# Performance work log

Measured on AMD Instinct MI355X. Metric: run time of the kernel, lower is better.

## Reference

```python
import math
import jax, jax.numpy as jnp
from jax import lax

D_MODEL = 1024
BATCH = 4
SEQ = 8192
DEPTH = 2

PLE_DIM = 256
N_EVEN = (DEPTH + 1) // 2
N_ODD = DEPTH // 2

DA_HEADS = 4
DA_HEAD_DIM = 64
DA_V_DIM = 2 * DA_HEAD_DIM
DA_QK_WIDTH = DA_HEADS * 2 * DA_HEAD_DIM
DA_WIDTH = DA_HEADS * DA_V_DIM

HG_HEADS = 4
HG_KDIM = 128
HG_VDIM = 128
HG_KWIDTH = HG_HEADS * HG_KDIM
HG_WIDTH = HG_HEADS * HG_VDIM
HG_CHUNK = 64

DL_HEADS = 16
DL_HEAD_DIM = D_MODEL // DL_HEADS
DL_PAIRS = ((128, 1), (512, 4), (2048, 16))

FFN_DIM = 4 * D_MODEL
ROPE_THETA = 500000.0
ROT_DIM = 64 // 4
ALPHA = (2 * DEPTH) ** 0.25
BETA = (8 * DEPTH) ** -0.25
LN_EPS = 1e-5
Q_BLOCK = 128


def layer_norm(x, g, b):
    xf = x.astype(jnp.float32)
    mu = jnp.mean(xf, -1, keepdims=True)
    var = jnp.mean(jnp.square(xf - mu), -1, keepdims=True)
    return ((xf - mu) * lax.rsqrt(var + LN_EPS) * g + b).astype(x.dtype)


def rms_norm(x, g):
    xf = x.astype(jnp.float32)
    return (xf * lax.rsqrt(jnp.mean(xf * xf, -1, keepdims=True) + LN_EPS) * g).astype(x.dtype)


def rope_tables(seq):
    inv = ROPE_THETA ** (-jnp.arange(0, ROT_DIM, 2, dtype=jnp.float32) / ROT_DIM)
    ang = jnp.arange(seq, dtype=jnp.float32)[:, None] * inv[None, :]
    return jnp.cos(ang), jnp.sin(ang)


def partial_rope(x, cos, sin):
    half = ROT_DIM // 2
    x1, x2, xp = x[..., :half], x[..., half:ROT_DIM], x[..., ROT_DIM:]
    c, s = cos.astype(x.dtype), sin.astype(x.dtype)
    return jnp.concatenate([x1 * c - x2 * s, x1 * s + x2 * c, xp], axis=-1)


def diff_attention(qa, ka, va, lam_params, sub_g, lam_init, cos, sin):
    B, S = qa.shape[:2]
    q = partial_rope(qa.transpose(0, 2, 3, 1, 4), cos, sin) * (DA_HEAD_DIM ** -0.5)
    k = partial_rope(ka.transpose(0, 2, 3, 1, 4), cos, sin)
    v = va.transpose(0, 2, 1, 3)
    lp = lam_params.astype(jnp.float32)
    lam = jnp.exp(jnp.sum(lp[0] * lp[1])) - jnp.exp(jnp.sum(lp[2] * lp[3])) + lam_init
    nb = S // Q_BLOCK
    qb = q.reshape(B, DA_HEADS, 2, nb, Q_BLOCK, DA_HEAD_DIM).transpose(3, 0, 1, 2, 4, 5)
    kpos = jnp.arange(S)

    def block(args):
        qi, i = args
        s = jnp.einsum('bhcqd,bhckd->bhcqk', qi, k).astype(jnp.float32)
        qpos = i * Q_BLOCK + jnp.arange(Q_BLOCK)
        s = jnp.where(kpos[None, :] <= qpos[:, None], s, -jnp.inf)
        pr = jax.nn.softmax(s, axis=-1)
        a = pr[:, :, 0] - lam * pr[:, :, 1]
        return jnp.einsum('bhqk,bhkd->bhqd', a.astype(v.dtype), v)

    o = lax.map(block, (qb, jnp.arange(nb)))
    o = o.transpose(1, 2, 0, 3, 4).reshape(B, DA_HEADS, S, DA_V_DIM)
    o = rms_norm(o, sub_g) * (1.0 - lam_init)
    return o.transpose(0, 2, 1, 3).reshape(B, S, DA_WIDTH)


def hgrn2(hq, hf, hi, hg, lb, out_g):
    B, S, H, dk = hq.shape
    dv = hi.shape[-1]
    f32 = jnp.float32
    q = jax.nn.silu(hq.astype(f32))
    f = lb + (1.0 - lb) * jax.nn.sigmoid(hf.astype(f32))
    kk = 1.0 - f
    logf = jnp.log(f)
    C = HG_CHUNK
    n = S // C

    def chunks(t):
        return t.reshape(B, n, C, H, t.shape[-1]).transpose(1, 0, 3, 2, 4)

    qc, kc, lc, vc = chunks(q), chunks(kk), chunks(logf), chunks(hi.astype(f32))
    b = jnp.cumsum(lc, axis=-2)
    b_last = b[..., C - 1:C, :]
    b_mid = b[..., C // 2 - 1:C // 2, :]
    a = jnp.einsum('nbhtk,nbhsk->nbhts', qc * jnp.exp(b - b_mid), kc * jnp.exp(b_mid - b))
    a = jnp.where(jnp.tril(jnp.ones((C, C), bool)), a, 0.0)
    o_intra = jnp.einsum('nbhts,nbhsv->nbhtv', a, vc)
    q_out = qc * jnp.exp(b)
    k_st = kc * jnp.exp(b_last - b)
    decay = jnp.exp(b_last[..., 0, :])

    def step(state, xs):
        qo, ks, vv, dc = xs
        o_inter = jnp.einsum('bhtk,bhkv->bhtv', qo, state)
        state = dc[..., None] * state + jnp.einsum('bhsk,bhsv->bhkv', ks, vv)
        return state, o_inter

    s0 = jnp.zeros((B, H, dk, dv), f32)
    _, o_inter = lax.scan(step, s0, (q_out, k_st, vc, decay))
    o = (o_intra + o_inter).transpose(1, 0, 3, 2, 4).reshape(B, S, H, dv)
    o = rms_norm(o, out_g) * jax.nn.silu(hg.astype(f32))
    return o.reshape(B, S, H * dv).astype(hi.dtype)


def even_mixer(x, w_in, w_out, lam_params, sub_g, lb, hg_g, lam_init, cos, sin):
    B, S, _ = x.shape
    h = x @ w_in
    sizes = (DA_QK_WIDTH, DA_QK_WIDTH, DA_WIDTH, HG_KWIDTH, HG_KWIDTH, HG_WIDTH, HG_WIDTH)
    cuts = [sum(sizes[:i + 1]) for i in range(len(sizes) - 1)]
    qa, ka, va, hq, hf, hi, hg = jnp.split(h, cuts, axis=-1)
    o_a = diff_attention(qa.reshape(B, S, DA_HEADS, 2, DA_HEAD_DIM),
                         ka.reshape(B, S, DA_HEADS, 2, DA_HEAD_DIM),
                         va.reshape(B, S, DA_HEADS, DA_V_DIM),
                         lam_params, sub_g, lam_init, cos, sin)
    o_b = hgrn2(hq.reshape(B, S, HG_HEADS, HG_KDIM), hf.reshape(B, S, HG_HEADS, HG_KDIM),
                hi.reshape(B, S, HG_HEADS, HG_VDIM), hg.reshape(B, S, HG_HEADS, HG_VDIM),
                lb.reshape(HG_HEADS, HG_KDIM), hg_g)
    return jnp.concatenate([o_a.astype(x.dtype), o_b.astype(x.dtype)], axis=-1) @ w_out


def dilated_branch(q, k, v, dil, span):
    B, H, S, hd = q.shape
    L = S // dil

    def to_res(t):
        return t.reshape(B, H, L, dil, hd).transpose(0, 1, 3, 2, 4)

    blk = span
    nb = -(-L // blk)
    pad = nb * blk - L

    def padl(t, front):
        return jnp.pad(t, ((0, 0), (0, 0), (0, 0), (front, pad), (0, 0)))

    qp = padl(to_res(q), 0).reshape(B, H, dil, nb, blk, hd)
    kp = padl(to_res(k), blk).reshape(B, H, dil, nb + 1, blk, hd)
    vp = padl(to_res(v), blk).reshape(B, H, dil, nb + 1, blk, hd)
    kw = jnp.concatenate([kp[:, :, :, :-1], kp[:, :, :, 1:]], axis=-2)
    vw = jnp.concatenate([vp[:, :, :, :-1], vp[:, :, :, 1:]], axis=-2)
    s = jnp.einsum('bhrnqd,bhrnkd->bhrnqk', qp, kw).astype(jnp.float32)
    a_idx = jnp.arange(blk)[:, None]
    c_idx = jnp.arange(2 * blk)[None, :]
    dist = blk + a_idx - c_idx
    key_idx = (jnp.arange(nb)[:, None, None] - 1) * blk + c_idx[None]
    valid = (dist >= 0)[None] & (dist <= span)[None] & (key_idx >= 0)
    s = jnp.where(valid, s, -jnp.inf)
    m = jnp.max(s, axis=-1, keepdims=True)
    e = jnp.exp(s - m)
    den = jnp.sum(e, axis=-1)
    o = jnp.einsum('bhrnqk,bhrnkd->bhrnqd', e.astype(v.dtype), vw) / den[..., None].astype(v.dtype)
    lse = m[..., 0] + jnp.log(den)
    o = o.reshape(B, H, dil, nb * blk, hd)[:, :, :, :L].transpose(0, 1, 3, 2, 4).reshape(B, H, S, hd)
    lse = lse.reshape(B, H, dil, nb * blk)[..., :L].transpose(0, 1, 3, 2).reshape(B, H, S)
    return o, lse


def odd_mixer(x, w_in, w_out, cos, sin):
    B, S, D = x.shape
    q, k, v = jnp.split(x @ w_in, 3, axis=-1)

    def heads(t):
        return t.reshape(B, S, DL_HEADS, DL_HEAD_DIM).transpose(0, 2, 1, 3)

    q = partial_rope(heads(q), cos, sin) * (DL_HEAD_DIM ** -0.5)
    k = partial_rope(heads(k), cos, sin)
    v = heads(v)
    outs, lses = [], []
    for (w, d) in DL_PAIRS:
        o, lse = dilated_branch(q, k, v, d, w // d)
        outs.append(o)
        lses.append(lse)
    wts = jax.nn.softmax(jnp.stack(lses, axis=0), axis=0)
    o = jnp.einsum('gbhs,gbhsd->bhsd', wts.astype(v.dtype), jnp.stack(outs, axis=0))
    return o.transpose(0, 2, 1, 3).reshape(B, S, D) @ w_out


def setup_inputs(seed: int = 0) -> dict:
    key = jax.random.key(seed)
    ks = jax.random.split(key, 20)
    f32 = jnp.float32

    def nrm(k, shape, s):
        return jax.random.normal(k, shape, f32) * s

    def gain(k, shape):
        return 1.0 + 0.02 * jax.random.normal(k, shape, f32)

    even_in = 2 * DA_QK_WIDTH + DA_WIDTH + 2 * HG_KWIDTH + 2 * HG_WIDTH
    return {
        "x": nrm(ks[0], (BATCH, SEQ, D_MODEL), 1.0),
        "p": nrm(ks[1], (DEPTH, BATCH, SEQ, PLE_DIM), 1.0),
        "ev_w_in": nrm(ks[2], (N_EVEN, D_MODEL, even_in), D_MODEL ** -0.5),
        "ev_w_out": nrm(ks[3], (N_EVEN, DA_WIDTH + HG_WIDTH, D_MODEL), BETA * (DA_WIDTH + HG_WIDTH) ** -0.5),
        "da_lambda": nrm(ks[4], (N_EVEN, 4, DA_HEAD_DIM), 0.1),
        "da_subln_g": gain(ks[5], (N_EVEN, DA_V_DIM)),
        "hg_lb_logits": nrm(ks[6], (N_EVEN + 1, HG_KWIDTH), 0.1),
        "hg_norm_g": gain(ks[7], (N_EVEN, HG_VDIM)),
        "od_w_in": nrm(ks[8], (N_ODD, D_MODEL, 3 * D_MODEL), D_MODEL ** -0.5),
        "od_w_out": nrm(ks[9], (N_ODD, D_MODEL, D_MODEL), BETA * D_MODEL ** -0.5),
        "ln1_g": gain(ks[10], (DEPTH, D_MODEL)),
        "ln1_b": nrm(ks[11], (DEPTH, D_MODEL), 0.02),
        "ffn_w1": nrm(ks[12], (DEPTH, D_MODEL, FFN_DIM), D_MODEL ** -0.5),
        "ffn_w2": nrm(ks[13], (DEPTH, FFN_DIM, D_MODEL), BETA * FFN_DIM ** -0.5),
        "ln2_g": gain(ks[14], (DEPTH, D_MODEL)),
        "ln2_b": nrm(ks[15], (DEPTH, D_MODEL), 0.02),
        "ple_w_proj": nrm(ks[16], (DEPTH, PLE_DIM, D_MODEL), PLE_DIM ** -0.5),
        "ple_w_gate": nrm(ks[17], (DEPTH, D_MODEL, D_MODEL), D_MODEL ** -0.5),
        "ple_norm_g": gain(ks[18], (DEPTH, D_MODEL)),
    }


def reference(x, p, ev_w_in, ev_w_out, da_lambda, da_subln_g, hg_lb_logits, hg_norm_g,
              od_w_in, od_w_out, ln1_g, ln1_b, ffn_w1, ffn_w2, ln2_g, ln2_b,
              ple_w_proj, ple_w_gate, ple_norm_g):
    S = x.shape[1]
    cos, sin = rope_tables(S)
    lb_all = jnp.cumsum(jax.nn.softmax(hg_lb_logits.astype(jnp.float32), axis=0), axis=0)
    for l in range(DEPTH):
        j = l // 2
        if l % 2 == 0:
            lam_init = 0.8 - 0.6 * math.exp(-0.3 * l)
            mix = even_mixer(x, ev_w_in[j], ev_w_out[j], da_lambda[j], da_subln_g[j],
                             lb_all[j], hg_norm_g[j], lam_init, cos, sin)
        else:
            mix = odd_mixer(x, od_w_in[j], od_w_out[j], cos, sin)
        x = layer_norm(ALPHA * x + mix, ln1_g[l], ln1_b[l])
        hdn = jnp.square(jax.nn.relu(x @ ffn_w1[l]))
        x = layer_norm(ALPHA * x + hdn @ ffn_w2[l], ln2_g[l], ln2_b[l])
        e = rms_norm(p[l] @ ple_w_proj[l], ple_norm_g[l])
        x = x + jax.nn.sigmoid(x @ ple_w_gate[l]) * e
    return x
```

## Files before the change

### kernel.hip

```cpp
#include <hip/hip_runtime.h>
#include <hip/hip_cooperative_groups.h>
#include <cstdio>
#include <cstdint>
namespace cg = cooperative_groups;
namespace pg8 {
#define PG8_LAS __attribute__((address_space(3)))
typedef unsigned short bf16_t;
typedef short bf16x8 __attribute__((ext_vector_type(8)));
typedef float f32x4 __attribute__((ext_vector_type(4)));
typedef unsigned u32x4 __attribute__((ext_vector_type(4)));
constexpr int BM = 256, BK = 64, HALF = 128, HTB = HALF * BK * 2  , STAGE_BYTES = 8 * HTB, NXCD = 8, WGM = 8;

__host__ __device__ __forceinline__ int lds_byte(int r, int c) { const int st = (r >> 4) * 2 + (c >> 5), rr = r & 15, cc = c & 31, ob = rr * 64 + cc * 2; return st * 1024 + (ob ^ (((ob >> 9) & 1) << 5)); }
__host__ __device__ __forceinline__ void stage_rc(int b, int& R, int& C) { const int st = b / 1024, sb = b % 1024, swz = sb ^ (((sb >> 9) & 1) << 5); R = (st >> 1) * 16 + swz / 64; C = (st & 1) * 32 + (swz % 64) / 2; }
__host__ __device__ __forceinline__ int perm32(int rho) { const int n = rho >> 4, i = rho & 15; return 8 * (i >> 2) + 4 * n + (i & 3); }

struct Unit { int pm, pn; };
struct Gemm { const bf16_t* A; const bf16_t* Bt; int M, N, K; };

struct StaticOrder {
    int nM, nN, nwg, G, c;
    __host__ __device__ void init(int M, int N, int G_, int c_) { nM = M / BM; nN = N / BM; nwg = nM * nN; G = G_; c = c_; }
    __host__ __device__ bool next(int i, Unit& u) const {
        const long L = (long)i * G + c; if (L >= nwg) return false;
// ... 185 lines not shown
        const float sc = (colt < scale_cols) ? QSCALE : 1.f;
#pragma unroll
        for (int ai = 0; ai < 2; ++ai)
#pragma unroll
            for (int m = 0; m < 4; ++m) { bf16_t* rowp = O + (size_t)(row0 + ai * HALF + m * 16) * ldc + col0;
#pragma unroll
                for (int bj = 0; bj < 2; ++bj) { f32x4 v0 = acc[ai][bj][m][0], v1 = acc[ai][bj][m][1];
                    if (act == 1) {
#pragma unroll
                        for (int e = 0; e < 4; ++e) { float a = fmaxf(v0[e], 0.f), b = fmaxf(v1[e], 0.f); v0[e] = a * a; v1[e] = b * b; } }
                    v0 = v0 * sc; v1 = v1 * sc; u32x4 w; w.x = cvt_pk_bf16(v0[0], v0[1]); w.y = cvt_pk_bf16(v0[2], v0[3]); w.z = cvt_pk_bf16(v1[0], v1[1]); w.w = cvt_pk_bf16(v1[2], v1[3]);
                    *(u32x4*)(rowp + bj * HALF) = w; } }
    }
};
struct EpiResid {
    static constexpr bool PERM = false, AFTER_DRAIN = false;
    const bf16_t* xinb; bf16_t* outb; const float* st_in; const float* g; const float* b; float* st_out;
    __device__ __forceinline__ void operator()(f32x4 (&acc)[2][2][4][2], const Unit& u, int wr, int wc, int fr, int fq) const {
        typedef unsigned u32x2v __attribute__((ext_vector_type(2)));
        { int ln_; asm volatile("v_mbcnt_lo_u32_b32 %0, -1, 0\n\tv_mbcnt_hi_u32_b32 %0, -1, %0" : "=v"(ln_)); fr = ln_ & 15; fq = ln_ >> 4; }
        const int lane = fq * 16 + fr;
        const int col0 = u.pn * BM + wc * 32 + 4 * fq;
        f32x4 gv[2][2], bv[2][2];
        if (st_in) {
#pragma unroll
            for (int bj = 0; bj < 2; ++bj)
#pragma unroll
                for (int n = 0; n < 2; ++n) { gv[bj][n] = *(const f32x4*)(g + col0 + bj * HALF + n * 16); bv[bj][n] = *(const f32x4*)(b + col0 + bj * HALF + n * 16); } }
#pragma unroll
        for (int ai = 0; ai < 2; ++ai) {
            const int rowa = u.pm * BM + ai * HALF + wr * 64 + fr;
            float mu[4], rstd[4];
            u32x2v xw[4][2][2];
#pragma unroll
            for (int m = 0; m < 4; ++m)
#pragma unroll
                for (int bj = 0; bj < 2; ++bj)
#pragma unroll
                    for (int n = 0; n < 2; ++n) xw[m][bj][n] = *(const u32x2v*)(xinb + (size_t)(rowa + m * 16) * 1024 + col0 + bj * HALF + n * 16);
#pragma unroll
            for (int m = 0; m < 4; ++m) { mu[m] = 0.f; rstd[m] = 1.f;
                if (st_in) { const f32x2 sv = *(const f32x2*)(st_in + 2 * (rowa + m * 16)); mu[m] = sv.x * (1.f / 1024.f); rstd[m] = __builtin_amdgcn_rsqf(sv.y * (1.f / 1024.f) - mu[m] * mu[m] + 1e-5f); } }
#pragma unroll
            for (int m = 0; m < 4; ++m) { const int row = rowa + m * 16; const size_t off = (size_t)row * 1024 + col0;
                float s1 = 0.f, s2 = 0.f;
#pragma unroll
                for (int bj = 0; bj < 2; ++bj)
#pragma unroll
                    for (int n = 0; n < 2; ++n) { const size_t o2 = off + bj * HALF + n * 16;
                        const u32x2v w0 = xw[m][bj][n]; f32x4 x1 = {__uint_as_float(w0.x << 16), __uint_as_float(w0.x & 0xffff0000u), __uint_as_float(w0.y << 16), __uint_as_float(w0.y & 0xffff0000u)};
                        if (st_in) x1 = (x1 - mu[m]) * rstd[m] * gv[bj][n] + bv[bj][n];
                        const f32x4 y = x1 * 1.4142135623730951f + acc[ai][bj][m][n];
                        u32x2v w; w.x = cvt_pk_bf16(y[0], y[1]); w.y = cvt_pk_bf16(y[2], y[3]); *(u32x2v*)(outb + o2) = w;
                        s1 += (y[0] + y[1]) + (y[2] + y[3]); s2 += (y[0] * y[0] + y[1] * y[1]) + (y[2] * y[2] + y[3] * y[3]); }
                s1 += shx(s1, 16, lane); s1 += shx(s1, 32, lane); s2 += shx(s2, 16, lane); s2 += shx(s2, 32, lane);
                if (fq == 0) { atomicAdd(st_out + 2 * row, s1); atomicAdd(st_out + 2 * row + 1, s2); } }
            asm volatile("" ::: "memory");
        }
    }
};
struct EpiE {
    static constexpr bool PERM = true, AFTER_DRAIN = false;
    bf16_t* O; float* rowss;
    __device__ __forceinline__ void operator()(f32x4 (&acc)[2][2][4][2], const Unit& u, int wr, int wc, int fr, int fq) const {
        { int ln_; asm volatile("v_mbcnt_lo_u32_b32 %0, -1, 0\n\tv_mbcnt_hi_u32_b32 %0, -1, %0" : "=v"(ln_)); fr = ln_ & 15; fq = ln_ >> 4; }
        const int row0 = u.pm * BM + wr * 64 + fr; const int col0 = u.pn * BM + wc * 32 + 8 * fq; const int lane = fq * 16 + fr;
#pragma unroll
        for (int ai = 0; ai < 2; ++ai)
#pragma unroll
            for (int m = 0; m < 4; ++m) { const int row = row0 + ai * HALF + m * 16; bf16_t* rowp = O + (size_t)row * 1024 + col0; float ss = 0.f;
#pragma unroll
                for (int bj = 0; bj < 2; ++bj) { const f32x4 v0 = acc[ai][bj][m][0], v1 = acc[ai][bj][m][1];
                    ss += (v0[0] * v0[0] + v0[1] * v0[1]) + (v0[2] * v0[2] + v0[3] * v0[3]) + (v1[0] * v1[0] + v1[1] * v1[1]) + (v1[2] * v1[2] + v1[3] * v1[3]);
                    u32x4 w; w.x = cvt_pk_bf16(v0[0], v0[1]); w.y = cvt_pk_bf16(v0[2], v0[3]); w.z = cvt_pk_bf16(v1[0], v1[1]); w.w = cvt_pk_bf16(v1[2], v1[3]);
                    *(u32x4*)(rowp + bj * HALF) = w; }
                ss += shx(ss, 16, lane); ss += shx(ss, 32, lane);
                if (fq == 0) atomicAdd(rowss + row, ss); }
    }
};
struct EpiGate {
    static constexpr bool PERM = false, AFTER_DRAIN = false;
    float* x; const bf16_t* yb; const float* st; const float* g2; const float* b2; const float* c1; const float* c2; const bf16_t* E; const float* rowss; const float* gp; bf16_t* xb;
    __device__ __forceinline__ void operator()(f32x4 (&acc)[2][2][4][2], const Unit& u, int wr, int wc, int fr, int fq) const {
        typedef unsigned u32x2v __attribute__((ext_vector_type(2)));
        { int ln_; asm volatile("v_mbcnt_lo_u32_b32 %0, -1, 0\n\tv_mbcnt_hi_u32_b32 %0, -1, %0" : "=v"(ln_)); fr = ln_ & 15; fq = ln_ >> 4; }
        const int col0 = u.pn * BM + wc * 32 + 4 * fq;
#pragma unroll
        for (int ai = 0; ai < 2; ++ai)
#pragma unroll
        for (int mp = 0; mp < 2; ++mp) {
            const int rowa = u.pm * BM + ai * HALF + wr * 64 + mp * 32 + fr;
            const bf16_t* ybp = yb + (size_t)rowa * 1024 + col0; const bf16_t* ep = E + (size_t)rowa * 1024 + col0;
            u32x2v yw[2][2][2], ew[2][2][2]; float mu[2], rstd[2], rs[2];
#pragma unroll
            for (int m = 0; m < 2; ++m)
#pragma unroll
                for (int bj = 0; bj < 2; ++bj)
#pragma unroll
                    for (int n = 0; n < 2; ++n) { const int o2 = m * 16 * 1024 + bj * HALF + n * 16; yw[m][bj][n] = *(const u32x2v*)(ybp + o2); ew[m][bj][n] = *(const u32x2v*)(ep + o2); }
#pragma unroll
            for (int m = 0; m < 2; ++m) { const int row = rowa + m * 16; const f32x2 sv = *(const f32x2*)(st + 2 * row); rs[m] = rowss[row]; mu[m] = sv.x; rstd[m] = sv.y; }
#pragma unroll
            for (int m = 0; m < 2; ++m) { rs[m] = __builtin_amdgcn_rsqf(rs[m] * (1.0f / 1024.0f) + 1e-5f); mu[m] *= (1.f / 1024.f); rstd[m] = __builtin_amdgcn_rsqf(rstd[m] * (1.f / 1024.f) - mu[m] * mu[m] + 1e-5f); }
#pragma unroll
            for (int bj = 0; bj < 2; ++bj)
#pragma unroll
                for (int n = 0; n < 2; ++n) { const int c = col0 + bj * HALF + n * 16;
                    const f32x4 gv = *(const f32x4*)(gp + c), g2v = *(const f32x4*)(g2 + c), b2v = *(const f32x4*)(b2 + c), c1v = *(const f32x4*)(c1 + c), c2v = *(const f32x4*)(c2 + c);
#pragma unroll
                    for (int m = 0; m < 2; ++m) { const size_t o2 = (size_t)(rowa + m * 16) * 1024 + c;
                        const u32x2v w0 = yw[m][bj][n], ev = ew[m][bj][n];
                        const f32x4 yv = {__uint_as_float(w0.x << 16), __uint_as_float(w0.x & 0xffff0000u), __uint_as_float(w0.y << 16), __uint_as_float(w0.y & 0xffff0000u)};
                        const f32x4 ef = {__uint_as_float(ev.x << 16), __uint_as_float(ev.x & 0xffff0000u), __uint_as_float(ev.y << 16), __uint_as_float(ev.y & 0xffff0000u)};
                        const f32x4 xv = (yv - mu[m]) * rstd[m] * g2v + b2v;
                        const f32x4 a = (acc[ai][bj][2 * mp + m][n] - mu[m] * c1v) * rstd[m] + c2v; f32x4 o;
#pragma unroll
                        for (int e = 0; e < 4; ++e) o[e] = xv[e] + ef[e] * rs[m] * gv[e] * __builtin_amdgcn_rcpf(1.f + __expf(-a[e]));
                        if (x) *(f32x4*)(x + o2) = o;
                        if (xb) { u32x2v w; w.x = cvt_pk_bf16(o[0], o[1]); w.y = cvt_pk_bf16(o[2], o[3]); *(u32x2v*)(xb + o2) = w; } } }
            asm volatile("" ::: "memory");
        }
    }
};
}
#define PG8_SP2 true
#define PG8_ALIGN true
#include <hip/hip_bf16.h>
#include <cmath>
namespace attn_body {
using bf16=__hip_bfloat16;
using bf16x8=__attribute__((ext_vector_type(8)))short;
using s16x4=__attribute__((ext_vector_type(4)))short;
using f32x16=__attribute__((ext_vector_type(16)))float;
using u32x4=__attribute__((ext_vector_type(4)))unsigned;
// ... 372 lines not shown
        o[4] = bflo(a0.z) - lam * bflo(a1.z); o[5] = bfhi(a0.z) - lam * bfhi(a1.z); o[6] = bflo(a0.w) - lam * bflo(a1.w); o[7] = bfhi(a0.w) - lam * bfhi(a1.w);
        float ss = 0.f;
#pragma unroll
        for (int e = 0; e < 8; ++e) ss += o[e] * o[e];
        ss += shx(ss, 1, lane); ss += shx(ss, 2, lane); ss += shx(ss, 4, lane); ss += shx(ss, 8, lane);
        const float rs = 1.f / sqrtf(ss * (1.f / 128.f) + LN_EPS);
        v4u w; w.x = pk2(o[0] * rs * gv[0], o[1] * rs * gv[1]); w.y = pk2(o[2] * rs * gv[2], o[3] * rs * gv[3]); w.z = pk2(o[4] * rs * gv[4], o[5] * rs * gv[5]); w.w = pk2(o[6] * rs * gv[6], o[7] * rs * gv[7]);
        *(v4u*)(MIX + (size_t)m * 1024 + h * 128 + d0) = w;
    }
}
namespace hg {
constexpr int P_QA = 272, P_QO = 264, P_TR = 320;
constexpr int O_QA = 0, O_KA = O_QA + 64 * P_QA, O_QO = O_KA + 64 * P_QA, O_KST = O_QO + 64 * P_QO, O_V = O_KST + 64 * P_TR, O_OST = O_V + 64 * P_TR, O_TOT = O_OST + 64 * 132 * 4, O_DEC = O_TOT + 2048, O_END = O_DEC + 512;
static_assert(O_END <= 131072, "hgrn lds");
template <bool OUT>
__device__ __forceinline__ void item(LAS unsigned char* L, const u16* __restrict__ H, int it, const float* __restrict__ lbv, float* Send, float* Drun, const float* __restrict__ outg, u16* MIX, const int tid) {
    const int  lane = tid & 63, w = __builtin_amdgcn_readfirstlane(tid >> 6), r = lane & 31, h = lane >> 5;
    const int tt = w & 1, vt = w >> 1;
    const int bh = it >> 4, run = it & 15, b = bh >> 2, hh = bh & 3;
    const int kd = tid & 127, seg = tid >> 7;
    const size_t row0 = (size_t)b * 8192 + (size_t)run * 512;
    const float lb = lbv[hh * 128 + kd];
    LAS float* TOT = (LAS float*)(L + O_TOT); LAS float* DEC = (LAS float*)(L + O_DEC); LAS float* OST = (LAS float*)(L + O_OST);
    f32x16 S[4];
#pragma unroll
    for (int k = 0; k < 4; ++k) S[k] = f32x16{};
    if (OUT) {
        for (int rp = 0; rp < run; ++rp) { const int ip = bh * 16 + rp;
#pragma unroll
            for (int k = 0; k < 4; ++k)
#pragma unroll
                for (int i = 0; i < 16; ++i) S[k][i] = Drun[ip * 128 + 32 * k + crow(i, h)] * S[k][i] + Send[((((size_t)ip * 4 + vt) * 4 + k) * 16 + i) * 64 + lane];
        }
    }
    float bsum = 0.f;
    u16 nf[16], nq[16]; v4u nv[2];
#define HG_ISSUE(rowc_) do { _Pragma("unroll") for (int i = 0; i < 16; ++i) { const u16* p = H + ((rowc_) + seg * 16 + i) * NIN0 + hh * 128 + kd; nf[i] = p[2048]; if (OUT) nq[i] = p[1536]; } \
        _Pragma("unroll") for (int n = 0; n < 2; ++n) { const int id = tid + 512 * n, t = id >> 4, c = id & 15; nv[n] = *(const v4u*)(H + ((rowc_) + t) * NIN0 + 2560 + hh * 128 + c * 8); } } while (0)
    HG_ISSUE(row0);
    for (int ch = 0; ch < 8; ++ch) {
        const size_t rowc = row0 + ch * 64;
        float fg[16], cs[16], hq[16];
#pragma unroll
        for (int i = 0; i < 16; ++i) { fg[i] = bf2f(nf[i]); if (OUT) hq[i] = bf2f(nq[i]); }
#pragma unroll
        for (int n = 0; n < 2; ++n) { const int id = tid + 512 * n, t = id >> 4, c = id & 15; *(LAS v4u*)(L + O_V + t * P_TR + c * 16) = nv[n]; }
        if (ch + 1 < 8) HG_ISSUE(rowc + 64);
        float runs = 0.f;
// ... 61 lines not shown
                for (int e = 0; e < 4; ++e) { const float g0 = bflo(gw_[e]), g1 = bfhi(gw_[e]); const int c = 8 * j + 2 * e;
                    const float y0 = o[c] * rs * outg[c8 * 16 + c] * (g0 * __builtin_amdgcn_rcpf(1.f + __expf(-g0))), y1 = o[c + 1] * rs * outg[c8 * 16 + c + 1] * (g1 * __builtin_amdgcn_rcpf(1.f + __expf(-g1)));
                    ow[e] = pk2(y0, y1); }
                *(v4u*)(op + 8 * j) = (v4u){ow[0], ow[1], ow[2], ow[3]}; }
        }
    }
    if (!OUT) {
        if (tt == 0) {
#pragma unroll
            for (int k = 0; k < 4; ++k)
#pragma unroll
                for (int i = 0; i < 16; ++i) Send[((((size_t)it * 4 + vt) * 4 + k) * 16 + i) * 64 + lane] = S[k][i]; }
        if (seg == 0) Drun[it * 128 + kd] = __expf(bsum);
    }
}
}

__device__ __forceinline__ void dil_task(LAS unsigned char* Lw, const u16* __restrict__ QKV, int task, u16* OBg0, u16* OBg1, u16* OBg2, float* LSE, int lane) {
    const int r = lane & 31, h = lane >> 5;
    const int bh = task / 768, rem = task - bh * 768, g = rem >> 8, j = rem & 255;
    const int sh = 2 * g, res = j >> (8 - sh), qt = j & ((256 >> sh) - 1);
    const int b = bh >> 4, hd = bh & 15;
    const size_t rowb = (size_t)b * 8192;
    const int qpos = res + ((32 * qt + r) << sh);
    const u16* qp = QKV + (rowb + qpos) * NIN1 + hd * 64;
    bf16x8 qf[4];
#pragma unroll
    for (int ks = 0; ks < 4; ++ks) qf[ks] = *(const bf16x8*)(qp + 16 * ks + 8 * h);
    f32x16 X[5];
#pragma unroll
// ... 117 lines not shown
}
__device__ __forceinline__ void dil_merge(const u16* OB0, const u16* OB1, const u16* OB2, const float* LSE, u16* MIX, int gw, int NGW, int lane) {
    const int hd = lane >> 2, dq = (lane & 3) * 16;
    for (int m = gw; m < MTOK; m += NGW) {
        const float l0 = LSE[((size_t)m) * 16 + hd], l1 = LSE[((size_t)MTOK + m) * 16 + hd], l2 = LSE[((size_t)2 * MTOK + m) * 16 + hd];
        const float mx = fmaxf(l0, fmaxf(l1, l2)); float w0 = __expf(l0 - mx), w1 = __expf(l1 - mx), w2 = __expf(l2 - mx); const float iz = 1.f / (w0 + w1 + w2); w0 *= iz; w1 *= iz; w2 *= iz;
        const size_t off = (size_t)m * 1024 + hd * 64 + dq;
#pragma unroll
        for (int j = 0; j < 2; ++j) { const v4u a = *(const v4u*)(OB0 + off + 8 * j), bq = *(const v4u*)(OB1 + off + 8 * j), c = *(const v4u*)(OB2 + off + 8 * j);
            const unsigned aw[4] = {a.x, a.y, a.z, a.w}, bw[4] = {bq.x, bq.y, bq.z, bq.w}, cw[4] = {c.x, c.y, c.z, c.w}; unsigned ow[4];
#pragma unroll
            for (int e = 0; e < 4; ++e) ow[e] = pk2(w0 * bflo(aw[e]) + w1 * bflo(bw[e]) + w2 * bflo(cw[e]), w0 * bfhi(aw[e]) + w1 * bfhi(bw[e]) + w2 * bfhi(cw[e]));
            *(v4u*)(MIX + off + 8 * j) = (v4u){ow[0], ow[1], ow[2], ow[3]}; }
    }
}
#ifndef REP_PRO
#define REP_PRO 1
#endif
#ifndef REP_P1
#define REP_P1 1
#endif
#ifndef REP_HGA
#define REP_HGA 1
#endif
#ifndef REP_HGC
#define REP_HGC 1
#endif
#ifndef REP_CMB
#define REP_CMB 1
#endif
// ... 32 lines not shown
                const unsigned og = bar_add(&bar[3072]);
                if (og + 1u == k * nx) bar_add(&bar[3136]);
                else while (bar_ld(&bar[3136]) < k) __builtin_amdgcn_s_sleep(1);
                __builtin_amdgcn_fence(__ATOMIC_ACQUIRE, "agent");
                bar_add(&bar[2048 + 64 * x]);
                asm volatile("s_waitcnt vmcnt(0)" ::: "memory");
            } else {
                while (bar_ld(&bar[2048 + 64 * x]) < k) __builtin_amdgcn_s_sleep(1);
                __builtin_amdgcn_fence(__ATOMIC_ACQUIRE, "agent");
                asm volatile("s_waitcnt vmcnt(0)" ::: "memory");
            }
        }
    }
    __syncthreads();
}
template <class Epi>
__device__ __forceinline__ void run_gemm(LAS unsigned char* lds, const u16* A, const u16* Bt, int N, int K, const Epi& E, int tid) {
    asm volatile("" : "+v"(tid));
    pg8::Gemm g{A, Bt, MTOK, N, K}; pg8::StaticOrder S; S.init(MTOK, N, (int)gridDim.x, (int)blockIdx.x);
    pg8::gemm_phase<Epi, pg8::StaticOrder, PG8_ALIGN, PG8_SP2>(lds, g, S, E, tid);
}
__global__ void __launch_bounds__(512, 2) fwd_kernel(Args A) {
    extern __shared__ __attribute__((aligned(16))) unsigned char lds_raw[];
    LAS unsigned char* lds = (LAS unsigned char*)lds_raw;
    cg::grid_group grid = cg::this_grid();
    const int wave0 = __builtin_amdgcn_readfirstlane((int)threadIdx.x >> 6);
#define tid0 (wave0 * 64 + fresh_lane())
    const int G = gridDim.x, bx = blockIdx.x;
    const int vcu = (G % 8 == 0) ? (bx % 8) * (G / 8) + bx / 8 : bx;
    const int NGW = G * 8;
#define PHASE_IDS() int tid = tid0; asm volatile("" : "+v"(tid)); const int lane = tid & 63, wave = __builtin_amdgcn_readfirstlane(tid >> 6), gw = bx * 8 + wave; (void)lane; (void)gw;
    unsigned char* ws = A.ws;
    float* rowss0 = (float*)(ws + WS_ROWSS); float* stats0 = (float*)(ws + WS_STATS); const float* cvec0 = (const float*)(ws + WS_CVEC); const float* lbv = (const float*)(ws + WS_MISC); const float* cs = (const float*)(ws + WS_CS);
    u16* XB = (u16*)(ws + WS_XB); u16* MIX = (u16*)(ws + WS_MIX); u16* HB = (u16*)(ws + WS_HB); u16* AUX = (u16*)(ws + WS_AUX);
    float* HGS = (float*)(ws + WS_HGS); float* HGD = (float*)(ws + WS_HGD); float* LSE = (float*)(ws + WS_LSE); u16* OB1 = (u16*)(ws + WS_OB1);
// ... 7 lines not shown
    for (int rep_ = 0; rep_ < REP_PRO; ++rep_) { { PHASE_IDS(); prologue(A, lds, gw, NGW, wave, lane); } }
    grid.sync();
    { unsigned cnt = 0, mine = 0;
#pragma unroll
      for (unsigned jx = 0; jx < 16; ++jx) { const unsigned c = bar_ld(&barw[64 * jx]); cnt += (c > 0u) ? 1u : 0u; mine = (jx == myx) ? c : mine; }
      nloc = (unsigned)__builtin_amdgcn_readfirstlane((int)mine); nxc = (unsigned)__builtin_amdgcn_readfirstlane((int)cnt); }

    for (int l = 0; l < 2; ++l) {
        const u16* Ain = (l == 0) ? XB : (const u16*)X;
        if (l == 0) {
            for (int rep_ = 0; rep_ < REP_P1; ++rep_) { { pg8::EpiStore E{HB, NIN0, 0, 1024, 512, cs, nullptr, nullptr, nullptr}; run_gemm(lds, Ain, (const u16*)(ws + WS_WIN0), NIN0, 1024, E, tid0); } }
            GSYNC();
#ifndef NO_HGA
            for (int rep_ = 0; rep_ < REP_HGA; ++rep_) { for (int it = vcu; it < 256; it += G) { PHASE_IDS(); hg::item<false>(lds, HB, it, lbv, HGS, HGD, nullptr, nullptr, tid); } }
#endif
            __syncthreads();
            for (int rep_ = 0; rep_ < REP_ATT; ++rep_)
            for (int i = 0; i < 2048; ++i) {
                int tidA = tid0; asm volatile("" : "+v"(tidA));
                int pair, qb;
                if (G == 256) { if (i >= 8) break; const int s = vcu & 3, k = 7 - i; pair = vcu >> 2; qb = 4 * k + ((k & 1) ? 3 - s : s); }
                else { const int u = vcu + i * G; if (u >= 2048) break; pair = u >> 5; qb = 31 - (u & 31); }
                const int b = pair >> 4, vh = pair & 15, hh = vh >> 2, c = (vh >> 1) & 1, half = vh & 1;
#ifndef NO_ATTN
                attn_body::attn_unit<8>(b, (2 * hh + c) * 64, 512 + (2 * hh + c) * 64, 1024 + hh * 128 + half * 64, vh * 64, qb,
                                        (const attn_body::bf16*)HB, (const attn_body::bf16*)HB, (const attn_body::bf16*)HB, (attn_body::bf16*)AUX, (char*)lds_raw, tidA);
#endif
            }
            GSYNC();
#ifndef NO_HGC
            for (int rep_ = 0; rep_ < REP_HGC; ++rep_) { for (int it = vcu; it < 256; it += G) { PHASE_IDS(); hg::item<true>(lds, HB, it, lbv, HGS, HGD, A.hg_norm_g, MIX, tid); } }
#endif
            for (int rep_ = 0; rep_ < REP_CMB; ++rep_) { { PHASE_IDS(); diff_combine(AUX, MIX, A.da_lambda, A.da_subln_g, gw, NGW, lane); } }
            GSYNC();
        } else {
            { pg8::EpiStore E{HB, NIN1, 0, 2048, 1024, cs, nullptr, nullptr, nullptr}; run_gemm(lds, Ain, (const u16*)(ws + WS_WIN1), NIN1, 1024, E, tid0); }
            GSYNC();
#ifndef NO_DIL
            for (int rep_ = 0; rep_ < REP_DIL; ++rep_) { { PHASE_IDS(); dl::phase(lds, HB, AUX, OB1, XB, LSE, vcu, G, tid); } }
#endif
            GSYNC();
            for (int rep_ = 0; rep_ < REP_MRG; ++rep_) { { PHASE_IDS(); dil_merge(AUX, OB1, XB, LSE, MIX, gw, NGW, lane); } }
            GSYNC();
        }
        float* rowss = rowss0 + (size_t)l * MTOK; float* st1 = stats0 + (size_t)(2 * l) * MTOK * 2; float* st2 = stats0 + (size_t)(2 * l + 1) * MTOK * 2; const float* cv = cvec0 + l * 10240;
        { PHASE_IDS(); p_rows(A.p + (size_t)l * MTOK * PLE, AUX, gw, NGW, lane); }
        { pg8::EpiResid E{Ain, XB, nullptr, nullptr, nullptr, st1}; run_gemm(lds, MIX, (const u16*)(ws + (l == 0 ? WS_WOUT0 : WS_WOUT1)), 1024, 1024, E, tid0); }
        GSYNC();
        for (int rep_ = 0; rep_ < REP_P6; ++rep_) { pg8::EpiStore E{HB, FFD, 1, 0, 0, cs, st1, cv, cv + 4096}; run_gemm(lds, XB, (const u16*)(ws + WS_W1 + l * 8 * MiB), FFD, 1024, E, tid0); }
        { pg8::EpiE E{MIX, rowss}; run_gemm(lds, AUX, (const u16*)(ws + WS_WP + l * (MiB / 2)), 1024, PLE, E, tid0); }
        GSYNC();
#ifdef PROBE_FFN2
        { pg8::EpiStore E{AUX, 1024, 0, 0, 0, cs, nullptr, nullptr, nullptr}; run_gemm(lds, HB, (const u16*)(ws + WS_W2 + l * 8 * MiB), 1024, FFD, E, tid0); }
#endif
        { pg8::EpiResid E{XB, XB, st1, A.ln1_g + l * 1024, A.ln1_b + l * 1024, st2}; run_gemm(lds, HB, (const u16*)(ws + WS_W2 + l * 8 * MiB), 1024, FFD, E, tid0); }
        GSYNC();
        { pg8::EpiGate E{l == 0 ? (float*)nullptr : X, XB, st2, A.ln2_g + l * 1024, A.ln2_b + l * 1024, cv + 8192, cv + 9216, MIX, rowss, A.ple_norm_g + l * 1024, l == 0 ? (u16*)X : (u16*)nullptr}; run_gemm(lds, XB, (const u16*)(ws + WS_WG + l * 2 * MiB), 1024, 1024, E, tid0); }
        if (l == 0) GSYNC();
    }
#ifdef PROBE_BARS
    for (int i = 0; i < PROBE_BARS; ++i) GSYNC();
#endif
}

extern "C" void kernel_launch(void* const* d_in, const int* in_sizes, int n_in, void* d_out, int out_size, void* d_ws, size_t ws_size, hipStream_t stream) {
    static int grid = 0;
    if (grid == 0) {
        if (n_in != 19 || out_size != MTOK * DMODEL || ws_size < WS_END) { fprintf(stderr, "kernel_launch: unexpected shapes (n_in %d, out %d, ws %zu)\n", n_in, out_size, ws_size); grid = -1; return; }
        int dev = 0, cus = 0, per_cu = 0;
        if (hipGetDevice(&dev) != hipSuccess || hipDeviceGetAttribute(&cus, hipDeviceAttributeMultiprocessorCount, dev) != hipSuccess) { grid = -1; return; }
        if (hipFuncSetAttribute((const void*)fwd_kernel, hipFuncAttributeMaxDynamicSharedMemorySize, LDS_BYTES) != hipSuccess) { fprintf(stderr, "kernel_launch: hipFuncSetAttribute failed\n"); grid = -1; return; }
        if (hipOccupancyMaxActiveBlocksPerMultiprocessor(&per_cu, (const void*)fwd_kernel, 512, LDS_BYTES) != hipSuccess || per_cu < 1) { fprintf(stderr, "kernel_launch: occupancy query says %d\n", per_cu); per_cu = 1; }
// ... 14 lines not shown
```

Measured before the change: 3.168 ms.

## Widen residual/gate epilogue accesses and parallelize HGRN chunk-state scan

New measurement: 3.083 ms. 2.7% less time.

```diff
diff --git a/kernel.hip b/kernel.hip
--- a/kernel.hip
+++ b/kernel.hip
@@ -223,30 +223,27 @@
     }
 };
 struct EpiResid {
-    static constexpr bool PERM = false, AFTER_DRAIN = false;
+    static constexpr bool PERM = true, AFTER_DRAIN = false;
     const bf16_t* xinb; bf16_t* outb; const float* st_in; const float* g; const float* b; float* st_out;
     __device__ __forceinline__ void operator()(f32x4 (&acc)[2][2][4][2], const Unit& u, int wr, int wc, int fr, int fq) const {
-        typedef unsigned u32x2v __attribute__((ext_vector_type(2)));
         { int ln_; asm volatile("v_mbcnt_lo_u32_b32 %0, -1, 0\n\tv_mbcnt_hi_u32_b32 %0, -1, %0" : "=v"(ln_)); fr = ln_ & 15; fq = ln_ >> 4; }
         const int lane = fq * 16 + fr;
-        const int col0 = u.pn * BM + wc * 32 + 4 * fq;
+        const int col0 = u.pn * BM + wc * 32 + 8 * fq;
         f32x4 gv[2][2], bv[2][2];
         if (st_in) {
 #pragma unroll
             for (int bj = 0; bj < 2; ++bj)
 #pragma unroll
-                for (int n = 0; n < 2; ++n) { gv[bj][n] = *(const f32x4*)(g + col0 + bj * HALF + n * 16); bv[bj][n] = *(const f32x4*)(b + col0 + bj * HALF + n * 16); } }
+                for (int n = 0; n < 2; ++n) { gv[bj][n] = *(const f32x4*)(g + col0 + bj * HALF + n * 4); bv[bj][n] = *(const f32x4*)(b + col0 + bj * HALF + n * 4); } }
 #pragma unroll
         for (int ai = 0; ai < 2; ++ai) {
             const int rowa = u.pm * BM + ai * HALF + wr * 64 + fr;
             float mu[4], rstd[4];
-            u32x2v xw[4][2][2];
+            u32x4 xw[4][2];
 #pragma unroll
             for (int m = 0; m < 4; ++m)
 #pragma unroll
-                for (int bj = 0; bj < 2; ++bj)
-#pragma unroll
-                    for (int n = 0; n < 2; ++n) xw[m][bj][n] = *(const u32x2v*)(xinb + (size_t)(rowa + m * 16) * 1024 + col0 + bj * HALF + n * 16);
+                for (int bj = 0; bj < 2; ++bj) xw[m][bj] = *(const u32x4*)(xinb + (size_t)(rowa + m * 16) * 1024 + col0 + bj * HALF);
 #pragma unroll
             for (int m = 0; m < 4; ++m) { mu[m] = 0.f; rstd[m] = 1.f;
                 if (st_in) { const f32x2 sv = *(const f32x2*)(st_in + 2 * (rowa + m * 16)); mu[m] = sv.x * (1.f / 1024.f); rstd[m] = __builtin_amdgcn_rsqf(sv.y * (1.f / 1024.f) - mu[m] * mu[m] + 1e-5f); } }
@@ -254,16 +251,17 @@
             for (int m = 0; m < 4; ++m) { const int row = rowa + m * 16; const size_t off = (size_t)row * 1024 + col0;
                 float s1 = 0.f, s2 = 0.f;
 #pragma unroll
-                for (int bj = 0; bj < 2; ++bj)
-#pragma unroll
-                    for (int n = 0; n < 2; ++n) { const size_t o2 = off + bj * HALF + n * 16;
-                        const u32x2v w0 = xw[m][bj][n]; f32x4 x1 = {__uint_as_float(w0.x << 16), __uint_as_float(w0.x & 0xffff0000u), __uint_as_float(w0.y << 16), __uint_as_float(w0.y & 0xffff0000u)};
-                        if (st_in) x1 = (x1 - mu[m]) * rstd[m] * gv[bj][n] + bv[bj][n];
-                        const f32x4 y = x1 * 1.4142135623730951f + acc[ai][bj][m][n];
-                        u32x2v w; w.x = cvt_pk_bf16(y[0], y[1]); w.y = cvt_pk_bf16(y[2], y[3]); *(u32x2v*)(outb + o2) = w;
-                        s1 += (y[0] + y[1]) + (y[2] + y[3]); s2 += (y[0] * y[0] + y[1] * y[1]) + (y[2] * y[2] + y[3] * y[3]); }
+                for (int bj = 0; bj < 2; ++bj) { const u32x4 w0 = xw[m][bj];
+                    f32x4 xa = {__uint_as_float(w0.x << 16), __uint_as_float(w0.x & 0xffff0000u), __uint_as_float(w0.y << 16), __uint_as_float(w0.y & 0xffff0000u)};
+                    f32x4 xb2 = {__uint_as_float(w0.z << 16), __uint_as_float(w0.z & 0xffff0000u), __uint_as_float(w0.w << 16), __uint_as_float(w0.w & 0xffff0000u)};
+                    if (st_in) { xa = (xa - mu[m]) * rstd[m] * gv[bj][0] + bv[bj][0]; xb2 = (xb2 - mu[m]) * rstd[m] * gv[bj][1] + bv[bj][1]; }
+                    const f32x4 ya = xa * 1.4142135623730951f + acc[ai][bj][m][0], yb2 = xb2 * 1.4142135623730951f + acc[ai][bj][m][1];
+                    u32x4 w; w.x = cvt_pk_bf16(ya[0], ya[1]); w.y = cvt_pk_bf16(ya[2], ya[3]); w.z = cvt_pk_bf16(yb2[0], yb2[1]); w.w = cvt_pk_bf16(yb2[2], yb2[3]);
+                    *(u32x4*)(outb + off + bj * HALF) = w;
+                    s1 += ((ya[0] + ya[1]) + (ya[2] + ya[3])) + ((yb2[0] + yb2[1]) + (yb2[2] + yb2[3]));
+                    s2 += ((ya[0] * ya[0] + ya[1] * ya[1]) + (ya[2] * ya[2] + ya[3] * ya[3])) + ((yb2[0] * yb2[0] + yb2[1] * yb2[1]) + (yb2[2] * yb2[2] + yb2[3] * yb2[3])); }
                 s1 += shx(s1, 16, lane); s1 += shx(s1, 32, lane); s2 += shx(s2, 16, lane); s2 += shx(s2, 32, lane);
-                if (fq == 0) { atomicAdd(st_out + 2 * row, s1); atomicAdd(st_out + 2 * row + 1, s2); } }
+                if (fq == 0 && st_out) { atomicAdd(st_out + 2 * row, s1); atomicAdd(st_out + 2 * row + 1, s2); } }
             asm volatile("" ::: "memory");
         }
     }
@@ -288,25 +286,21 @@
     }
 };
 struct EpiGate {
-    static constexpr bool PERM = false, AFTER_DRAIN = false;
+    static constexpr bool PERM = true, AFTER_DRAIN = false;
     float* x; const bf16_t* yb; const float* st; const float* g2; const float* b2; const float* c1; const float* c2; const bf16_t* E; const float* rowss; const float* gp; bf16_t* xb;
     __device__ __forceinline__ void operator()(f32x4 (&acc)[2][2][4][2], const Unit& u, int wr, int wc, int fr, int fq) const {
-        typedef unsigned u32x2v __attribute__((ext_vector_type(2)));
         { int ln_; asm volatile("v_mbcnt_lo_u32_b32 %0, -1, 0\n\tv_mbcnt_hi_u32_b32 %0, -1, %0" : "=v"(ln_)); fr = ln_ & 15; fq = ln_ >> 4; }
-        const int col0 = u.pn * BM + wc * 32 + 4 * fq;
+        const int col0 = u.pn * BM + wc * 32 + 8 * fq;
 #pragma unroll
         for (int ai = 0; ai < 2; ++ai)
 #pragma unroll
         for (int mp = 0; mp < 2; ++mp) {
             const int rowa = u.pm * BM + ai * HALF + wr * 64 + mp * 32 + fr;
-            const bf16_t* ybp = yb + (size_t)rowa * 1024 + col0; const bf16_t* ep = E + (size_t)rowa * 1024 + col0;
-            u32x2v yw[2][2][2], ew[2][2][2]; float mu[2], rstd[2], rs[2];
+            u32x4 yw[2][2], ew[2][2]; float mu[2], rstd[2], rs[2];
 #pragma unroll
             for (int m = 0; m < 2; ++m)
 #pragma unroll
-                for (int bj = 0; bj < 2; ++bj)
-#pragma unroll
-                    for (int n = 0; n < 2; ++n) { const int o2 = m * 16 * 1024 + bj * HALF + n * 16; yw[m][bj][n] = *(const u32x2v*)(ybp + o2); ew[m][bj][n] = *(const u32x2v*)(ep + o2); }
+                for (int bj = 0; bj < 2; ++bj) { const size_t o2 = (size_t)(rowa + m * 16) * 1024 + col0 + bj * HALF; yw[m][bj] = *(const u32x4*)(yb + o2); ew[m][bj] = *(const u32x4*)(E + o2); }
 #pragma unroll
             for (int m = 0; m < 2; ++m) { const int row = rowa + m * 16; const f32x2 sv = *(const f32x2*)(st + 2 * row); rs[m] = rowss[row]; mu[m] = sv.x; rstd[m] = sv.y; }
 #pragma unroll
@@ -314,19 +308,19 @@
 #pragma unroll
             for (int bj = 0; bj < 2; ++bj)
 #pragma unroll
-                for (int n = 0; n < 2; ++n) { const int c = col0 + bj * HALF + n * 16;
+                for (int n = 0; n < 2; ++n) { const int c = col0 + bj * HALF + n * 4;
                     const f32x4 gv = *(const f32x4*)(gp + c), g2v = *(const f32x4*)(g2 + c), b2v = *(const f32x4*)(b2 + c), c1v = *(const f32x4*)(c1 + c), c2v = *(const f32x4*)(c2 + c);
 #pragma unroll
                     for (int m = 0; m < 2; ++m) { const size_t o2 = (size_t)(rowa + m * 16) * 1024 + c;
-                        const u32x2v w0 = yw[m][bj][n], ev = ew[m][bj][n];
-                        const f32x4 yv = {__uint_as_float(w0.x << 16), __uint_as_float(w0.x & 0xffff0000u), __uint_as_float(w0.y << 16), __uint_as_float(w0.y & 0xffff0000u)};
-                        const f32x4 ef = {__uint_as_float(ev.x << 16), __uint_as_float(ev.x & 0xffff0000u), __uint_as_float(ev.y << 16), __uint_as_float(ev.y & 0xffff0000u)};
+                        const unsigned y0 = n ? yw[m][bj].z : yw[m][bj].x, y1 = n ? yw[m][bj].w : yw[m][bj].y, e0 = n ? ew[m][bj].z : ew[m][bj].x, e1 = n ? ew[m][bj].w : ew[m][bj].y;
+                        const f32x4 yv = {__uint_as_float(y0 << 16), __uint_as_float(y0 & 0xffff0000u), __uint_as_float(y1 << 16), __uint_as_float(y1 & 0xffff0000u)};
+                        const f32x4 ef = {__uint_as_float(e0 << 16), __uint_as_float(e0 & 0xffff0000u), __uint_as_float(e1 << 16), __uint_as_float(e1 & 0xffff0000u)};
                         const f32x4 xv = (yv - mu[m]) * rstd[m] * g2v + b2v;
                         const f32x4 a = (acc[ai][bj][2 * mp + m][n] - mu[m] * c1v) * rstd[m] + c2v; f32x4 o;
 #pragma unroll
                         for (int e = 0; e < 4; ++e) o[e] = xv[e] + ef[e] * rs[m] * gv[e] * __builtin_amdgcn_rcpf(1.f + __expf(-a[e]));
                         if (x) *(f32x4*)(x + o2) = o;
-                        if (xb) { u32x2v w; w.x = cvt_pk_bf16(o[0], o[1]); w.y = cvt_pk_bf16(o[2], o[3]); *(u32x2v*)(xb + o2) = w; } } }
+                        if (xb) { typedef unsigned u32x2v __attribute__((ext_vector_type(2))); u32x2v w; w.x = cvt_pk_bf16(o[0], o[1]); w.y = cvt_pk_bf16(o[2], o[3]); *(u32x2v*)(xb + o2) = w; } } }
             asm volatile("" ::: "memory");
         }
     }
@@ -729,7 +723,7 @@
 constexpr int O_QA = 0, O_KA = O_QA + 64 * P_QA, O_QO = O_KA + 64 * P_QA, O_KST = O_QO + 64 * P_QO, O_V = O_KST + 64 * P_TR, O_OST = O_V + 64 * P_TR, O_TOT = O_OST + 64 * 132 * 4, O_DEC = O_TOT + 2048, O_END = O_DEC + 512;
 static_assert(O_END <= 131072, "hgrn lds");
 template <bool OUT>
-__device__ __forceinline__ void item(LAS unsigned char* L, const u16* __restrict__ H, int it, const float* __restrict__ lbv, float* Send, float* Drun, const float* __restrict__ outg, u16* MIX, const int tid) {
+__device__ __forceinline__ void item(LAS unsigned char* L, const u16* __restrict__ H, int it, const float* __restrict__ lbv, float* Send, float* Drun, const float* __restrict__ outg, u16* MIX, const int tid, const float* Sst = nullptr) {
     const int  lane = tid & 63, w = __builtin_amdgcn_readfirstlane(tid >> 6), r = lane & 31, h = lane >> 5;
     const int tt = w & 1, vt = w >> 1;
     const int bh = it >> 4, run = it & 15, b = bh >> 2, hh = bh & 3;
@@ -740,13 +734,11 @@
     f32x16 S[4];
 #pragma unroll
     for (int k = 0; k < 4; ++k) S[k] = f32x16{};
-    if (OUT) {
-        for (int rp = 0; rp < run; ++rp) { const int ip = bh * 16 + rp;
-#pragma unroll
-            for (int k = 0; k < 4; ++k)
-#pragma unroll
-                for (int i = 0; i < 16; ++i) S[k][i] = Drun[ip * 128 + 32 * k + crow(i, h)] * S[k][i] + Send[((((size_t)ip * 4 + vt) * 4 + k) * 16 + i) * 64 + lane];
-        }
+    if (OUT && run > 0) {
+#pragma unroll
+        for (int k = 0; k < 4; ++k)
+#pragma unroll
+            for (int i = 0; i < 16; ++i) S[k][i] = Sst[((((size_t)it * 4 + vt) * 4 + k) * 16 + i) * 64 + lane];
     }
     float bsum = 0.f;
     u16 nf[16], nq[16]; v4u nv[2];
@@ -838,6 +830,18 @@
         if (seg == 0) Drun[it * 128 + kd] = __expf(bsum);
     }
 }
+__device__ __forceinline__ void scan(const float* __restrict__ Send, const float* __restrict__ Drun, float* Sst, int gtid, int nthreads) {
+    for (int idx = gtid; idx < 16 * 16384; idx += nthreads) {
+        const int bh = idx >> 14, e = idx & 16383, lane = e & 63, i = (e >> 6) & 15, k = (e >> 10) & 3;
+        const int kd = 32 * k + crow(i, lane >> 5);
+        float sv[15], dv[15];
+#pragma unroll
+        for (int r = 0; r < 15; ++r) { sv[r] = Send[(size_t)(bh * 16 + r) * 16384 + e]; dv[r] = Drun[(bh * 16 + r) * 128 + kd]; }
+        float st = 0.f;
+#pragma unroll
+        for (int r = 0; r < 15; ++r) { st = dv[r] * st + sv[r]; Sst[(size_t)(bh * 16 + r + 1) * 16384 + e] = st; }
+    }
+}
 }
 
 __device__ __forceinline__ void dil_task(LAS unsigned char* Lw, const u16* __restrict__ QKV, int task, u16* OBg0, u16* OBg1, u16* OBg2, float* LSE, int lane) {
@@ -985,6 +989,9 @@
             *(v4u*)(MIX + off + 8 * j) = (v4u){ow[0], ow[1], ow[2], ow[3]}; }
     }
 }
+#ifndef HEAVY_ALIGN
+#define HEAVY_ALIGN true
+#endif
 #ifndef REP_PRO
 #define REP_PRO 1
 #endif
@@ -1047,11 +1054,11 @@
     }
     __syncthreads();
 }
-template <class Epi>
+template <bool ALIGN = true, class Epi>
 __device__ __forceinline__ void run_gemm(LAS unsigned char* lds, const u16* A, const u16* Bt, int N, int K, const Epi& E, int tid) {
     asm volatile("" : "+v"(tid));
-    pg8::Gemm g{A, Bt, MTOK, N, K}; pg8::StaticOrder S; S.init(MTOK, N, (int)gridDim.x, (int)blockIdx.x);
-    pg8::gemm_phase<Epi, pg8::StaticOrder, PG8_ALIGN, PG8_SP2>(lds, g, S, E, tid);
+    pg8::Gemm g{A, Bt, MTOK, N, K}; int Gl = (int)gridDim.x, bxl = (int)blockIdx.x; asm volatile("" : "+s"(Gl), "+s"(bxl)); pg8::StaticOrder S; S.init(MTOK, N, Gl, bxl);
+    pg8::gemm_phase<Epi, pg8::StaticOrder, ALIGN, PG8_SP2>(lds, g, S, E, tid);
 }
 __global__ void __launch_bounds__(512, 2) fwd_kernel(Args A) {
     extern __shared__ __attribute__((aligned(16))) unsigned char lds_raw[];
@@ -1089,6 +1096,8 @@
 #ifndef NO_HGA
             for (int rep_ = 0; rep_ < REP_HGA; ++rep_) { for (int it = vcu; it < 256; it += G) { PHASE_IDS(); hg::item<false>(lds, HB, it, lbv, HGS, HGD, nullptr, nullptr, tid); } }
 #endif
+            GSYNC();
+            { PHASE_IDS(); hg::scan(HGS, HGD, (float*)X, bx * 512 + tid, NGW * 64); }
             __syncthreads();
             for (int rep_ = 0; rep_ < REP_ATT; ++rep_)
             for (int i = 0; i < 2048; ++i) {
@@ -1104,7 +1113,7 @@
             }
             GSYNC();
 #ifndef NO_HGC
-            for (int rep_ = 0; rep_ < REP_HGC; ++rep_) { for (int it = vcu; it < 256; it += G) { PHASE_IDS(); hg::item<true>(lds, HB, it, lbv, HGS, HGD, A.hg_norm_g, MIX, tid); } }
+            for (int rep_ = 0; rep_ < REP_HGC; ++rep_) { for (int it = vcu; it < 256; it += G) { PHASE_IDS(); hg::item<true>(lds, HB, it, lbv, HGS, HGD, A.hg_norm_g, MIX, tid, (const float*)X); } }
 #endif
             for (int rep_ = 0; rep_ < REP_CMB; ++rep_) { { PHASE_IDS(); diff_combine(AUX, MIX, A.da_lambda, A.da_subln_g, gw, NGW, lane); } }
             GSYNC();
@@ -1120,17 +1129,26 @@
         }
         float* rowss = rowss0 + (size_t)l * MTOK; float* st1 = stats0 + (size_t)(2 * l) * MTOK * 2; float* st2 = stats0 + (size_t)(2 * l + 1) * MTOK * 2; const float* cv = cvec0 + l * 10240;
         { PHASE_IDS(); p_rows(A.p + (size_t)l * MTOK * PLE, AUX, gw, NGW, lane); }
-        { pg8::EpiResid E{Ain, XB, nullptr, nullptr, nullptr, st1}; run_gemm(lds, MIX, (const u16*)(ws + (l == 0 ? WS_WOUT0 : WS_WOUT1)), 1024, 1024, E, tid0); }
+        { pg8::EpiResid E{Ain, XB, nullptr, nullptr, nullptr, st1}; run_gemm<HEAVY_ALIGN>(lds, MIX, (const u16*)(ws + (l == 0 ? WS_WOUT0 : WS_WOUT1)), 1024, 1024, E, tid0); }
+#ifdef PROBE_OUTP
+        { pg8::EpiStore E{HB + (size_t)64 * MiB, 1024, 0, 0, 0, cs, nullptr, nullptr, nullptr}; run_gemm(lds, MIX, (const u16*)(ws + WS_WOUT0), 1024, 1024, E, tid0); }
+#endif
+#ifdef PROBE_RESID
+        { pg8::EpiResid E{XB, HB + (size_t)64 * MiB, st1, A.ln1_g, A.ln1_b, PROBE_RESID == 2 ? (float*)nullptr : (float*)(HB + (size_t)96 * MiB)}; run_gemm(lds, MIX, (const u16*)(ws + WS_WOUT0), 1024, 1024, E, tid0); }
+#endif
         GSYNC();
         for (int rep_ = 0; rep_ < REP_P6; ++rep_) { pg8::EpiStore E{HB, FFD, 1, 0, 0, cs, st1, cv, cv + 4096}; run_gemm(lds, XB, (const u16*)(ws + WS_W1 + l * 8 * MiB), FFD, 1024, E, tid0); }
         { pg8::EpiE E{MIX, rowss}; run_gemm(lds, AUX, (const u16*)(ws + WS_WP + l * (MiB / 2)), 1024, PLE, E, tid0); }
         GSYNC();
+#ifdef PROBE_EGEMM
+        for (int q_ = 0; q_ < PROBE_EGEMM; ++q_) { pg8::EpiE E{AUX, (float*)(ws + WS_LSE)}; run_gemm(lds, AUX, (const u16*)(ws + WS_WP + l * (MiB / 2)), 1024, PLE, E, tid0); }
+#endif
 #ifdef PROBE_FFN2
         { pg8::EpiStore E{AUX, 1024, 0, 0, 0, cs, nullptr, nullptr, nullptr}; run_gemm(lds, HB, (const u16*)(ws + WS_W2 + l * 8 * MiB), 1024, FFD, E, tid0); }
 #endif
-        { pg8::EpiResid E{XB, XB, st1, A.ln1_g + l * 1024, A.ln1_b + l * 1024, st2}; run_gemm(lds, HB, (const u16*)(ws + WS_W2 + l * 8 * MiB), 1024, FFD, E, tid0); }
+        { pg8::EpiResid E{XB, XB, st1, A.ln1_g + l * 1024, A.ln1_b + l * 1024, st2}; run_gemm<HEAVY_ALIGN>(lds, HB, (const u16*)(ws + WS_W2 + l * 8 * MiB), 1024, FFD, E, tid0); }
         GSYNC();
-        { pg8::EpiGate E{l == 0 ? (float*)nullptr : X, XB, st2, A.ln2_g + l * 1024, A.ln2_b + l * 1024, cv + 8192, cv + 9216, MIX, rowss, A.ple_norm_g + l * 1024, l == 0 ? (u16*)X : (u16*)nullptr}; run_gemm(lds, XB, (const u16*)(ws + WS_WG + l * 2 * MiB), 1024, 1024, E, tid0); }
+        { pg8::EpiGate E{l == 0 ? (float*)nullptr : X, XB, st2, A.ln2_g + l * 1024, A.ln2_b + l * 1024, cv + 8192, cv + 9216, MIX, rowss, A.ple_norm_g + l * 1024, l == 0 ? (u16*)X : (u16*)nullptr}; run_gemm<HEAVY_ALIGN>(lds, XB, (const u16*)(ws + WS_WG + l * 2 * MiB), 1024, 1024, E, tid0); }
         if (l == 0) GSYNC();
     }
 #ifdef PROBE_BARS
```
